# Optimization experiments

Measured on AMD Instinct MI355X. Metric: run time of the kernel, lower is better.

Reference implementation:

```python
import math
import jax
import jax.numpy as jnp
from jax import lax

D_MODEL = 1024
BATCH = 32
SEQ = 256
DEPTH = 2
DEC_BATCH = 2
DEC_SEQ = 1024
PAST_LEN = 512

GRID_W = 64
D_FF = 2816
N_MOD = 9
NORM_EPS = 1e-6
CHUNK = 128
D_SSM = 256
SSM_HEADS = 4
SSM_HEAD_DIM = 64
SSM_STATE = 128
SSM_GROUPS = 2
SSM_CONV = 3
SSM_CONV_CH = D_SSM + 2 * SSM_GROUPS * SSM_STATE
SSM_IN = D_SSM + SSM_CONV_CH + 2 * SSM_HEADS
D_HY = 256
HY_ORDER = 2
HY_CONV = 3
HY_BANDS = 16
HY_EMB = 1 + 2 * HY_BANDS
HY_HIDDEN = 64
HY_FAST_DECAY = 0.3
HY_SLOW_DECAY = 1.5
HY_TARGET = 1e-2
HY_IN = (HY_ORDER + 1) * D_HY
HY_FILT = 2 * HY_ORDER * D_HY
D_RET = 256
RET_HEADS = 4
RET_HEAD_DIM = 64
RET_IN = 4 * D_RET
ATT_HEADS = 4
ATT_KV_HEADS = 2
HEAD_DIM = 64
D_ATT = ATT_HEADS * HEAD_DIM
ATT_IN = D_ATT + 2 * ATT_KV_HEADS * HEAD_DIM
WINDOW = 128
ATT_BLOCK = 128
ROPE_BASE = 10000.0

D_MIX = D_SSM + D_HY + D_RET + D_ATT
D_IN = SSM_IN + HY_IN + RET_IN + ATT_IN


def rmsnorm(x, w):
    xf = x.astype(jnp.float32)
    y = xf * lax.rsqrt(jnp.mean(xf * xf, axis=-1, keepdims=True) + NORM_EPS)
    return y.astype(x.dtype) * w


def modulate(x, shift, scale):
    return x * (1 + scale) + shift


def swiglu(h, w_in, w_out):
    gate, up = jnp.split(h @ w_in, 2, axis=-1)
    return (jax.nn.silu(gate) * up) @ w_out


def centred_conv(x, w, b):
    k, l = w.shape[0], x.shape[1]
    half = k // 2
    xp = jnp.pad(x, ((0, 0), (half, half), (0, 0)))
    out = xp[:, 0:l] * w[0]
    for i in range(1, k):
        out = out + xp[:, i:i + l] * w[i]
    return out + b


def chunked_scan(q, k, v, log_a, s0):
    f32 = jnp.float32
    b, l, h, n = q.shape
    p = v.shape[-1]
    nc = l // CHUNK
    qc = q.astype(f32).reshape(b, nc, CHUNK, h, n)
    kc = k.astype(f32).reshape(b, nc, CHUNK, h, n)
    vc = v.astype(f32).reshape(b, nc, CHUNK, h, p)
    cum = jnp.cumsum(log_a.astype(f32).reshape(b, nc, CHUNK, h), axis=2)
    mask = jnp.tril(jnp.ones((CHUNK, CHUNK), dtype=bool))[None, None, :, :, None]
    seg = cum[:, :, :, None, :] - cum[:, :, None, :, :]
    decay = jnp.exp(jnp.where(mask, seg, -jnp.inf))
    scores = jnp.einsum('bcihn,bcjhn->bcijh', qc, kc) * decay
    y_intra = jnp.einsum('bcijh,bcjhp->bcihp', scores, vc)
    tail = jnp.exp(cum[:, :, -1:, :] - cum)
    inc = jnp.einsum('bcjhn,bcjh,bcjhp->bchnp', kc, tail, vc)
    chunk_decay = jnp.exp(cum[:, :, -1, :])

    def step(s, inp):
        d, dinc = inp
        return d[..., None, None] * s + dinc, s

    s_final, s_prev = lax.scan(step, s0.astype(f32), (jnp.moveaxis(chunk_decay, 1, 0), jnp.moveaxis(inc, 1, 0)))
    s_prev = jnp.moveaxis(s_prev, 0, 1)
    y_inter = jnp.einsum('bcihn,bcih,bchnp->bcihp', qc, jnp.exp(cum), s_prev)
    y = (y_intra + y_inter).reshape(b, l, h, p).astype(v.dtype)
    return y, s_final


def bidir_scan(q, k_f, k_b, v, la_f, la_b, s0):
    y_f, s_f = chunked_scan(q, k_f, v, la_f, s0[:, 0])
    fl = lambda a: jnp.flip(a, axis=1)
    y_b, s_b = chunked_scan(fl(q), fl(k_b), fl(v), fl(la_b), s0[:, 1])
    return y_f + fl(y_b), jnp.stack([s_f, s_b], axis=1)


def ssd_mixer(u, conv_w, conv_b, dt_bias, a_log, d_skip, norm_w, s0):
    b, l, _ = u.shape
    z = u[..., :D_SSM]
    xbc = jax.nn.silu(centred_conv(u[..., D_SSM:D_SSM + SSM_CONV_CH], conv_w, conv_b))
    dt_raw = u[..., D_SSM + SSM_CONV_CH:].reshape(b, l, 2, SSM_HEADS)
    xs = xbc[..., :D_SSM].reshape(b, l, SSM_HEADS, SSM_HEAD_DIM)
    gs = SSM_GROUPS * SSM_STATE
    rep = SSM_HEADS // SSM_GROUPS
    bm = jnp.repeat(xbc[..., D_SSM:D_SSM + gs].reshape(b, l, SSM_GROUPS, SSM_STATE), rep, axis=2)
    cm = jnp.repeat(xbc[..., D_SSM + gs:].reshape(b, l, SSM_GROUPS, SSM_STATE), rep, axis=2)
    dt = jax.nn.softplus(dt_raw.astype(jnp.float32) + dt_bias.astype(jnp.float32))
    log_a = dt * (-jnp.exp(a_log.astype(jnp.float32)))
    k_f = bm * dt[:, :, 0, :, None]
    k_b = bm * dt[:, :, 1, :, None]
    y, s = bidir_scan(cm, k_f, k_b, xs, log_a[:, :, 0], log_a[:, :, 1], s0)
    y = (y + d_skip[:, None] * xs).reshape(b, l, D_SSM)
    return rmsnorm(y * jax.nn.silu(z), norm_w), s


def hyena_filters(l, w1, b1, w2, b2, w3, freq):
    f32 = jnp.float32
    pos = jnp.arange(l, dtype=f32)
    t = pos / (l - 1)
    bands = jnp.linspace(1e-4, HY_BANDS - 1, HY_BANDS, dtype=f32)
    ang = (2.0 * math.pi / l) * pos[:, None] * bands[None, :]
    feats = jnp.concatenate([t[:, None], jnp.cos(ang), -jnp.sin(ang)], axis=-1)
    fr = freq.astype(f32)
    h = jnp.sin(fr * (feats @ w1.astype(f32) + b1.astype(f32)))
    h = jnp.sin(fr * (h @ w2.astype(f32) + b2.astype(f32)))
    h = (h @ w3.astype(f32)).reshape(l, 2, HY_ORDER, D_HY)
    max_decay = math.log(HY_TARGET) / HY_FAST_DECAY
    min_decay = math.log(HY_TARGET) / HY_SLOW_DECAY
    deltas = jnp.abs(jnp.linspace(min_decay, max_decay, D_HY, dtype=f32))
    h = h * jnp.exp(-t[:, None] * deltas[None, :])[:, None, None, :]
    h_fwd, h_bwd = h[:, 0], h[:, 1]
    return jnp.concatenate([h_fwd, jnp.zeros((1, HY_ORDER, D_HY), f32), h_bwd[:0:-1]], axis=0)


def fft_long_conv(z, kern, d_bias):
    l = z.shape[1]
    zf = z.astype(jnp.float32)
    zk = jnp.fft.rfft(zf, n=2 * l, axis=1)
    kk = jnp.fft.rfft(kern, axis=0)
    y = jnp.fft.irfft(zk * kk[None], n=2 * l, axis=1)[:, :l]
    return (y + zf * d_bias.astype(jnp.float32)).astype(z.dtype)


def hyena_mixer(u, conv_w, conv_b, w1, b1, w2, b2, w3, freq, d_bias):
    l = u.shape[1]
    uc = centred_conv(u, conv_w, conv_b)
    v, x1, x2 = jnp.split(uc, 3, axis=-1)
    kern = hyena_filters(l, w1, b1, w2, b2, w3, freq)
    z = x1 * fft_long_conv(v, kern[:, 0], d_bias[0])
    z = x2 * fft_long_conv(z, kern[:, 1], d_bias[1])
    return z


def retention_mixer(u, decay_logit, gn_w, s0):
    b, l, _ = u.shape
    q, k, v, g = jnp.split(u, 4, axis=-1)
    hs = lambda a: a.reshape(b, l, RET_HEADS, RET_HEAD_DIM)
    q, k, v = hs(q), hs(k) * RET_HEAD_DIM ** -0.5, hs(v)
    log_g = jax.nn.log_sigmoid(decay_logit.astype(jnp.float32))
    la_f = jnp.broadcast_to(log_g[0], (b, l, RET_HEADS))
    la_b = jnp.broadcast_to(log_g[1], (b, l, RET_HEADS))
    y, s = bidir_scan(q, k, k, v, la_f, la_b, s0)
    yf = y.astype(jnp.float32)
    mu = jnp.mean(yf, axis=-1, keepdims=True)
    var = jnp.mean(jnp.square(yf - mu), axis=-1, keepdims=True)
    yn = ((yf - mu) * lax.rsqrt(var + NORM_EPS)).reshape(b, l, D_RET).astype(u.dtype) * gn_w
    return yn * jax.nn.silu(g), s


def axial_rope(x):
    l = x.shape[1]
    n_rows = l // GRID_W
    rows = jnp.repeat(jnp.arange(n_rows, dtype=jnp.float32), GRID_W)
    cols = jnp.tile(jnp.arange(GRID_W, dtype=jnp.float32), n_rows)
    nf = HEAD_DIM // 4
    inv = ROPE_BASE ** (-jnp.arange(nf, dtype=jnp.float32) / nf)

    def rot(xh, pos):
        ang = pos[:, None] * inv[None, :]
        c = jnp.cos(ang)[None, :, None, :]
        s = jnp.sin(ang)[None, :, None, :]
        x1 = xh[..., :nf].astype(jnp.float32)
        x2 = xh[..., nf:].astype(jnp.float32)
        return jnp.concatenate([x1 * c - x2 * s, x1 * s + x2 * c], axis=-1)

    half = HEAD_DIM // 2
    return jnp.concatenate([rot(x[..., :half], rows), rot(x[..., half:], cols)], axis=-1).astype(x.dtype)


def context_attention(q, k, v, sink):
    b, l = q.shape[:2]
    g = ATT_HEADS // ATT_KV_HEADS
    nb = l // ATT_BLOCK
    qb = q.reshape(b, nb, ATT_BLOCK, ATT_KV_HEADS, g, HEAD_DIM)
    sink_l = sink.astype(jnp.float32).reshape(ATT_KV_HEADS, g)[None, :, :, None, None]
    scale = HEAD_DIM ** -0.5

    def block(i):
        qi = lax.dynamic_index_in_dim(qb, i, axis=1, keepdims=False)
        s = jnp.einsum('bqkgd,bskd->bkgqs', qi, k).astype(jnp.float32) * scale
        s = jnp.concatenate([jnp.broadcast_to(sink_l, s.shape[:-1] + (1,)), s], axis=-1)
        p = jax.nn.softmax(s, axis=-1)[..., 1:].astype(v.dtype)
        return jnp.einsum('bkgqs,bskd->bqkgd', p, v)

    o = lax.map(block, jnp.arange(nb))
    return jnp.moveaxis(o, 0, 1).reshape(b, l, D_ATT)


def latent_attention(q, k, v, ck, cv, sink):
    b, l = q.shape[:2]
# ... rest of the reference not shown
```

## Files before the change

### kernel.hip

```cpp
#include <hip/hip_runtime.h>
#include <hip/hip_cooperative_groups.h>
#include <cstdio>
#include <cstdint>
namespace cg = cooperative_groups;

#ifndef MK_EN
#define MK_EN 0xFFFF
#endif
#define EN(b) ((MK_EN >> (b)) & 1)
#ifndef MK_KEEP
#define MK_KEEP 0x3F
#endif
#ifndef MK_REP
#define MK_REP 0
#endif
#define REP(b) ((MK_REP >> (b)) & 1)
#ifndef MK_MULTI
#define MK_MULTI 0
#endif

#define GAS __attribute__((address_space(1)))
#define LAS __attribute__((address_space(3)))
typedef unsigned short bf16;
typedef float f32x4 __attribute__((ext_vector_type(4)));
// ... 211 lines not shown
constexpr int DIN = 3336, DINP = 3584;
constexpr int U_Z = 0, U_XBC = 256, U_DT = 1024, U_HY = 1032, U_RET = 1800, U_ATT = 2824;
constexpr float EPS = 1e-6f;
constexpr int NPHASE = 25;

constexpr size_t MiB = 1u << 20;
constexpr size_t WS_CTL = 0, CTL_ZERO_BYTES = 65536;
constexpr int CW_BAR = 4096;
constexpr size_t WS_MOD = 1 * MiB;
constexpr size_t WS_HK = 2 * MiB, HK_LAYER = 6 * MiB, HK1024_OFF = 1310720;
constexpr size_t WS_W = 14 * MiB, W_LAYER = 42 * MiB;
constexpr size_t W_IN0 = 0, W_IN1 = 11 * MiB, W_OUT0 = 22 * MiB, W_OUT1 = 22 * MiB + 5767168, W_MI = 33 * MiB, W_MO = 40 * MiB;
constexpr size_t WS_H = 98 * MiB;
constexpr size_t WS_YMIX = 118 * MiB;
constexpr size_t WS_UA = 138 * MiB;
constexpr size_t WS_XBC = 208 * MiB;
constexpr size_t WS_SCAL = 223 * MiB;
constexpr size_t WS_QK = 238 * MiB;
constexpr size_t WS_YS = 253 * MiB;
constexpr size_t WS_YR = 273 * MiB;
constexpr size_t WS_Z1 = 293 * MiB;
constexpr size_t WS_APC = 303 * MiB;
constexpr size_t WS_APL = 320 * MiB;
constexpr size_t WS_END = 335 * MiB;
constexpr size_t APC_ML = (size_t)8192 * 4 * 2 * 64 * 4, APL_ML = (size_t)2048 * 4 * 7 * 64 * 4;

constexpr size_t O_Y = 0, O_CK = 10485760, O_CV = 12582912, O_SSD = 14680064, O_RET = 18874368;

constexpr int LDS_BYTES = 147456;

struct Args { const float* in[35]; float* out; unsigned char* ws; int ph_lo, ph_hi; };
typedef const __attribute__((address_space(4))) unsigned char* kargp_t;
__device__ __forceinline__ unsigned long long karg_u64(int off) { asm volatile("" : "+s"(off)); kargp_t kp = (kargp_t)__builtin_amdgcn_kernarg_segment_ptr(); return *(const __attribute__((address_space(4))) unsigned long long*)(kp + off); }
__device__ __forceinline__ int karg_i32(int off) { asm volatile("" : "+s"(off)); kargp_t kp = (kargp_t)__builtin_amdgcn_kernarg_segment_ptr(); return *(const __attribute__((address_space(4))) int*)(kp + off); }
#define INP(i) ((const float*)(const GAS float*)karg_u64(8 * (i)))
#define AOUT() ((float*)(GAS float*)karg_u64(8 * 35))
#define AWS() ((unsigned char*)(GAS unsigned char*)karg_u64(8 * 36))


#define LDS_WAIT() asm volatile("s_waitcnt lgkmcnt(0)" ::: "memory")
__device__ __forceinline__ float bf2f(unsigned short b) { return __uint_as_float(((unsigned)b) << 16); }
__device__ __forceinline__ unsigned f2bf(float f) { unsigned u = __float_as_uint(f); return (u + 0x7fffu + ((u >> 16) & 1u)) >> 16; }
__device__ __forceinline__ unsigned pk2(float lo, float hi) { return f2bf(lo) | (f2bf(hi) << 16); }
__device__ __forceinline__ float wave_sum(float v) {
#pragma unroll
    for (int o = 1; o < 64; o <<= 1) v += __shfl_xor(v, o);
    return v;
}
__device__ __forceinline__ float siluf(float v) { return v / (1.0f + __expf(-v)); }
__device__ __forceinline__ void seq_info(int sq, int& L, int& base) { if (sq < 32) { L = 256; base = sq * 256; } else { L = 1024; base = TCTX + (sq - 32) * 1024; } }

__device__ __forceinline__ void transpose_item(const float* __restrict__ W, int K, int Nsrc, bf16* WT, int k0, int n0, int drow0, LAS float* scr, int lane) {
    const int nn = n0 + (lane & 31); const bool ok = nn < Nsrc;
#pragma unroll 8
    for (int i = 0; i < 32; ++i) { const int kk = 2 * i + (lane >> 5); scr[kk * 33 + (lane & 31)] = ok ? W[(size_t)(k0 + kk) * Nsrc + nn] : 0.f; }
    LDS_WAIT();
    const int c = lane & 7;
#pragma unroll
    for (int j = 0; j < 4; ++j) { const int n = (lane >> 3) + 8 * j; const LAS float* s = scr + (8 * c) * 33 + n;
        u32x4 o; o.x = pk2(s[0 * 33], s[1 * 33]); o.y = pk2(s[2 * 33], s[3 * 33]); o.z = pk2(s[4 * 33], s[5 * 33]); o.w = pk2(s[6 * 33], s[7 * 33]);
        *(u32x4*)(WT + (size_t)(drow0 + n) * K + k0 + 8 * c) = o; }
    LDS_WAIT();
}

__device__ __forceinline__ void phase0(unsigned char* lds, int tid, int lane, int wave, int G) {
    const int bid = blockIdx.x;
    float* fl = (float*)lds;
    {
        const float* cc = INP(6); const float* cctx = INP(7); const float* wmod = INP(8); const float* bmod = INP(9);
        float* mod = (float*)(AWS() + WS_MOD);
        float* sc = fl;
        float* red = fl + 3072;
        for (int i = tid; i < 3072; i += NTHR) { const int ci = i >> 10, k = i & 1023; const float v = ci == 0 ? cctx[k] : cc[(ci - 1) * 1024 + k]; sc[i] = siluf(v); }
        __syncthreads();
        for (int it = bid; it < 288; it += G) {
            const int l = it / 144, col = (it % 144) * 64 + lane;
            const float* wp = wmod + ((size_t)l * 1024 + wave * 128) * 9216 + col;
            float a0 = 0.f, a1 = 0.f, a2 = 0.f;
#pragma unroll 8
            for (int k = 0; k < 128; ++k) { const float w = wp[(size_t)k * 9216]; const int kk = wave * 128 + k; a0 += sc[kk] * w; a1 += sc[1024 + kk] * w; a2 += sc[2048 + kk] * w; }
            red[(wave * 3 + 0) * 64 + lane] = a0; red[(wave * 3 + 1) * 64 + lane] = a1; red[(wave * 3 + 2) * 64 + lane] = a2;
            __syncthreads();
            if (tid < 192) { const int ci = tid >> 6, ln = tid & 63; float s = bmod[l * 9216 + (it % 144) * 64 + ln];
#pragma unroll
                for (int w = 0; w < 8; ++w) s += red[(w * 3 + ci) * 64 + ln];
                mod[((size_t)l * 3 + ci) * 9216 + (it % 144) * 64 + ln] = s; }
            __syncthreads();
        }
    }
    __syncthreads();
    {
        float* feats = fl;
        float* h1 = fl + 512;
        float* h2 = fl + 1024;
        const float MIN_DECAY = -3.0701134573253945f, MAX_DECAY = -15.350567286626973f;
        for (int it = bid; it < 320; it += G) {
            const int l = it / 160, r = it % 160; const int L = r < 32 ? 256 : 1024; const int pg = r < 32 ? r : r - 32;
            const float* w1 = INP(23) + l * 33 * 64; const float* b1 = INP(24) + l * 64; const float* w2 = INP(25) + l * 64 * 64; const float* b2 = INP(26) + l * 64;
            const float* w3 = INP(27) + (size_t)l * 64 * 1024; const float* fr = INP(28) + l * 64; const float* hb = INP(29) + l * 512;
            float* Hk = (float*)(AWS() + WS_HK + (size_t)l * HK_LAYER + (L == 256 ? 0 : HK1024_OFF));
            if (tid < 8 * 33) { const int pl = tid / 33, j = tid % 33; const float pos = (float)(pg * 8 + pl); float f;
                if (j == 0) f = pos / (float)(L - 1);
                else { const int b = (j - 1) & 15; const float band = 1e-4f + (float)b * ((15.0f - 1e-4f) / 15.0f); const float ang = (6.283185307179586f / (float)L) * pos * band; f = j <= 16 ? cosf(ang) : -sinf(ang); }
                feats[pl * 36 + j] = f; }
            __syncthreads();
            { const int pl = tid >> 6, j = tid & 63; float s = b1[j];
                for (int k = 0; k < 33; ++k) s += feats[pl * 36 + k] * w1[k * 64 + j];
                h1[pl * 64 + j] = sinf(fr[j] * s); }
            __syncthreads();
            { const int pl = tid >> 6, j = tid & 63; float s = b2[j];
                for (int k = 0; k < 64; ++k) s += h1[pl * 64 + k] * w2[k * 64 + j];
                h2[pl * 64 + j] = sinf(fr[j] * s); }
            __syncthreads();
#pragma unroll
            for (int cc = 0; cc < 2; ++cc) {
                const int col = tid + cc * 512;
                float acc[8];
#pragma unroll
                for (int p = 0; p < 8; ++p) acc[p] = 0.f;
                for (int k = 0; k < 64; ++k) { const float w = w3[k * 1024 + col];
#pragma unroll
                    for (int p = 0; p < 8; ++p) acc[p] += h2[p * 64 + k] * w; }
                const int c = col & 255, o = (col >> 8) & 1, dir = col >> 9;
                const float delta = fabsf(MIN_DECAY + (float)c * ((MAX_DECAY - MIN_DECAY) / 255.0f));
                float* Ho = Hk + (size_t)o * (2 * L - 1) * 256 + c;
#pragma unroll
                for (int p = 0; p < 8; ++p) { const int pos = pg * 8 + p; const float t = (float)pos / (float)(L - 1);
                    float v = acc[p] * __expf(-t * delta);
                    if (dir == 0) { if (pos == 0) v += hb[o * 256 + c]; Ho[(size_t)(L - 1 + pos) * 256] = v; }
                    else if (pos > 0) Ho[(size_t)(L - 1 - pos) * 256] = v; }
            }
            __syncthreads();
        }
    }
    __syncthreads();
    {
        LAS float* scr = (LAS float*)((LAS unsigned char*)lds + wave * 16384);
        const int gw = bid * NWAVES + wave, NGW = G * NWAVES;
        constexpr int I_IN = 16 * 176, I_OUT = 44 * 32, I_MI = 16 * 112, I_MO = 16 * 32, I_LAYER = 2 * I_IN + 2 * I_OUT + I_MI + I_MO;
        for (int it = gw; it < 2 * I_LAYER; it += NGW) {
            const int l = it / I_LAYER; int r = it % I_LAYER;
            unsigned char* wl = AWS() + WS_W + (size_t)l * W_LAYER;
            if (r < 2 * I_IN) { const int f = r / I_IN; r %= I_IN; const int kb = r / 176, nb = r % 176, n0 = nb * 32;
                const int isup = n0 >= DFF, ff = isup ? n0 - DFF : n0; const int drow0 = (ff >> 7) * 256 + isup * 128 + (ff & 127);
                transpose_item(INP(11) + (size_t)(l * 2 + f) * 1024 * 5632, 1024, 5632, (bf16*)(wl + (f ? W_IN1 : W_IN0)), kb * 64, n0, drow0, scr, lane); continue; }
            r -= 2 * I_IN;
            if (r < 2 * I_OUT) { const int f = r / I_OUT; r %= I_OUT; const int kb = r / 32, nb = r % 32;
                transpose_item(INP(12) + (size_t)(l * 2 + f) * 2816 * 1024, 2816, 1024, (bf16*)(wl + (f ? W_OUT1 : W_OUT0)), kb * 64, nb * 32, nb * 32, scr, lane); continue; }
            r -= 2 * I_OUT;
            if (r < I_MI) { const int kb = r / 112, nb = r % 112;
                transpose_item(INP(13) + (size_t)l * 1024 * DIN, 1024, DIN, (bf16*)(wl + W_MI), kb * 64, nb * 32, nb * 32, scr, lane); continue; }
            r -= I_MI;
            { const int kb = r / 32, nb = r % 32;
                transpose_item(INP(14) + (size_t)l * 1024 * 1024, 1024, 1024, (bf16*)(wl + W_MO), kb * 64, nb * 32, nb * 32, scr, lane); }
        }
    }
}

__device__ __forceinline__ void prep_phase(const float* xc, const float* xl, const float* nw, const float* modl, int p, bf16* H, int gw, int NGW, int lane) {
    f32x4 wv[4];
#pragma unroll
    for (int j = 0; j < 4; ++j) wv[j] = *(const f32x4*)(nw + 4 * lane + 256 * j);
    for (int row = gw; row < TT; row += NGW) {
        const float* x = (row < TCTX ? xc : xl) + (size_t)row * D;
        const int cidx = row < TCTX ? 0 : 1 + ((row - TCTX) >> 10);
        const float* sh = modl + (size_t)cidx * 9216 + (3 * p) * 1024; const float* sc = sh + 1024;
        f32x4 v[4]; float ss = 0.f;
#pragma unroll
        for (int j = 0; j < 4; ++j) { v[j] = *(const f32x4*)(x + 4 * lane + 256 * j); ss += (v[j].x * v[j].x + v[j].y * v[j].y) + (v[j].z * v[j].z + v[j].w * v[j].w); }
        const float rstd = rsqrtf(wave_sum(ss) * (1.0f / D) + EPS);
#pragma unroll
        for (int j = 0; j < 4; ++j) { const f32x4 s1 = *(const f32x4*)(sc + 4 * lane + 256 * j), s0 = *(const f32x4*)(sh + 4 * lane + 256 * j);
            const f32x4 y = (v[j] * rstd * wv[j]) * (s1 + 1.0f) + s0;
            u32x2 o; o.x = pk2(y.x, y.y); o.y = pk2(y.z, y.w);
            *(u32x2*)(H + (size_t)row * D + 4 * lane + 256 * j) = o; }
    }
}

__device__ __forceinline__ void m1_phase(int li, int gw, int NGW, int lane) {
    const bf16* U = (const bf16*)(AWS() + WS_UA);
    bf16* XBC = (bf16*)(AWS() + WS_XBC); float* QK = (float*)(AWS() + WS_QK);
    const float* cw = INP(15) + li * 3 * 768; const float* cb = INP(16) + li * 768;
    const float* qw = INP(32) + li * 64; const float* kw = INP(33) + li * 64;
    const float qwl = qw[lane], kwl = kw[lane];
    const int hf = lane >> 5, ri = lane & 31, fi = ri & 15;
    const float inv = exp2f(-(float)fi * (13.287712379549449f / 16.0f));
    for (int tok = gw; tok < TT; tok += NGW) {
        int sq, pos, L;
        if (tok < TCTX) { sq = tok >> 8; pos = tok & 255; L = 256; } else { sq = 32 + ((tok - TCTX) >> 10); pos = (tok - TCTX) & 1023; L = 1024; }
        const bf16* ur = U + (size_t)tok * DINP;
#pragma unroll
        for (int i = 0; i < 12; ++i) { const int ch = lane + 64 * i;
            const float c0 = bf2f(ur[U_XBC + ch]);
            const float cm = pos > 0 ? bf2f(ur[U_XBC + ch - DINP]) : 0.f;
            const float cp = pos < L - 1 ? bf2f(ur[U_XBC + ch + DINP]) : 0.f;
            const float v = cb[ch] + cw[ch] * cm + cw[768 + ch] * c0 + cw[1536 + ch] * cp;
            XBC[(size_t)tok * 768 + ch] = (bf16)f2bf(siluf(v)); }
        float sn = 0.f, cs = 1.f;
        if (sq >= 32) { const float pv = hf ? (float)(pos & 63) : (float)(pos >> 6); sincosf(pv * inv, &sn, &cs); }
#pragma unroll
        for (int h = 0; h < 6; ++h) {
            const float x = bf2f(ur[U_ATT + h * 64 + lane]);
            const float ss = wave_sum(x * x);
            float y = x * rsqrtf(ss * (1.0f / 64.0f) + EPS) * (h < 4 ? qwl : kwl);
            if (h >= 4 && sq < 32) AOUT()[O_CK + ((((size_t)sq * 2 + li) * 256 + pos) * 2 + (h - 4)) * 64 + lane] = y;
            if (sq >= 32) { const float yp = __shfl_xor(y, 16); y = (ri < 16) ? y * cs - yp * sn : yp * sn + y * cs; }
            QK[(size_t)tok * 384 + h * 64 + lane] = y;
        }
        if (sq < 32) {
#pragma unroll
            for (int kv = 0; kv < 2; ++kv) AOUT()[O_CV + ((((size_t)sq * 2 + li) * 256 + pos) * 2 + kv) * 64 + lane] = bf2f(ur[U_ATT + 384 + kv * 64 + lane]);
        }
    }
}

__device__ __forceinline__ void ssd_scalars(int li, int gw, int NGW, int lane) {
    const bf16* U = (const bf16*)(AWS() + WS_UA); float* SCG = (float*)(AWS() + WS_SCAL);
    for (int job = gw; job < 640; job += NGW) {
        const int cg = job >> 2, h = job & 3;
        const float dtb_f = INP(17)[(li * 2 + 0) * 4 + h], dtb_b = INP(17)[(li * 2 + 1) * 4 + h], an_f = -__expf(INP(18)[(li * 2 + 0) * 4 + h]), an_b = -__expf(INP(18)[(li * 2 + 1) * 4 + h]);
        const bf16* up = U + ((size_t)cg * 64 + lane) * DINP + U_DT + h;
        const float xf = bf2f(up[0]) + dtb_f, xb = bf2f(up[4]) + dtb_b;
        const float dtf = xf > 20.f ? xf : log1pf(__expf(xf)), dtbk = xb > 20.f ? xb : log1pf(__expf(xb));
        float cf = dtf * an_f, rc = dtbk * an_b;
#pragma unroll
        for (int o = 1; o < 64; o <<= 1) { const float t1 = __shfl_up(cf, o), t2 = __shfl_down(rc, o); if (lane >= o) cf += t1; if (lane + o < 64) rc += t2; }
        const float cfl = __shfl(cf, 63), rc0 = __shfl(rc, 0);
        float* o = SCG + (size_t)job * 576;
        o[lane] = cf; o[64 + lane] = rc; o[128 + lane] = dtf; o[192 + lane] = dtbk;
        o[256 + lane] = dtf * __expf(cfl - cf); o[320 + lane] = dtbk * __expf(rc0 - rc);
        o[384 + lane] = __expf(cf); o[448 + lane] = __expf(rc);
        if (lane == 0) { o[512] = __expf(cfl); o[513] = __expf(rc0); o[514] = 0.f; o[515] = 0.f; }
    }
}

typedef short sbf16x8 __attribute__((ext_vector_type(8)));
typedef float sf32x16 __attribute__((ext_vector_type(16)));
#define SC_MFMA(a, b, c) __builtin_amdgcn_mfma_f32_32x32x16_bf16((a), (b), (c), 0, 0, 0)
template <int N, bool SSD>
__device__ __forceinline__ void cscan_item(int li, int sq, int h, int pass, unsigned char* lds, int tid, int lane, int wave) {
    constexpr int RS = N + 8, TS = 72;
    constexpr int O_CQ = 0, O_BK = O_CQ + 64 * RS * 2, O_BKT = O_BK + 64 * RS * 2, O_VT = O_BKT + N * TS * 2, O_VWT = O_VT + 64 * TS * 2, O_ST = O_VWT + 64 * TS * 2,
                  O_YX = O_ST + 64 * RS * 2, O_SC = O_YX + 16384;
    static_assert(O_SC + 4096 <= 131072, "chunk scan LDS");
    constexpr int GR = 2 * (N / 8) + 8, R = (64 * GR) / NTHR;
    static_assert((64 * GR) % NTHR == 0, "chunk loader");
    int L, base; seq_info(sq, L, base);
    const int nch = L >> 6, g = h >> 1;
    const bf16* src = SSD ? (const bf16*)(AWS() + WS_XBC) : (const bf16*)(AWS() + WS_UA);
    const int sstr = SSD ? 768 : DINP;
    const int qoff = SSD ? 512 + g * 128 : U_RET + h * 64, koff = SSD ? 256 + g * 128 : U_RET + 256 + h * 64, voff = SSD ? h * 64 : U_RET + 512 + h * 64;
    float* Yout = (float*)(AWS() + (SSD ? WS_YS : WS_YR)) + (size_t)pass * TT * 256;
    const float* SCG = (const float*)(AWS() + WS_SCAL) + ((size_t)(base >> 6) * 4 + h) * 576;
    float* sc = (float*)(lds + O_SC);
    const int r = lane & 31, hh = lane >> 5;
    const bool has_state = SSD || wave < 4;
    const int nt = SSD ? (wave & 3) : (wave & 1), pt_s = SSD ? (wave >> 2) : ((wave >> 1) & 1);
    const int it = wave & 1, pt = (wave >> 1) & 1, kh = wave >> 2;
    uint4 pre[R]; f32x4 scv = (f32x4){0.f, 0.f, 0.f, 0.f}; float wj = 0.f;
    __syncthreads();
    if (!SSD) {
        const float d0 = INP(30)[(li * 2 + 0) * 4 + h], d1 = INP(30)[(li * 2 + 1) * 4 + h];
        const float lgf = -log1pf(__expf(-d0)), lgb = -log1pf(__expf(-d1));
        if (tid < 64) { const float cf = (float)(tid + 1) * lgf, rc = (float)(64 - tid) * lgb;
            sc[tid] = cf; sc[64 + tid] = rc; sc[128 + tid] = 0.125f; sc[192 + tid] = 0.125f;
// ... 411 lines not shown
        const unsigned x = xb_xcc_id();
        __builtin_amdgcn_s_waitcnt(0);
        unsigned nloc = st[0], nx = st[1];
        if (nloc == 0u) { xcd_barrier_complete(bar, x, nloc, nx); st[0] = nloc; st[1] = nx; }
        const unsigned old = xb_add(&bar[XB_XSUB(x)], 1u);
        const unsigned gen = old / nloc;
        if (old + 1u == (gen + 1u) * nloc) {
            __builtin_amdgcn_fence(__ATOMIC_RELEASE, "agent");
            asm volatile("s_waitcnt vmcnt(0)" ::: "memory");
            const unsigned og = xb_add(&bar[XB_TOP], 1u);
            const unsigned tg = og / nx;
            if (og + 1u == (tg + 1u) * nx) xb_add(&bar[XB_TOPGEN], 1u);
            else XB_SPIN(xb_ld(&bar[XB_TOPGEN]) == tg, bar);
            __builtin_amdgcn_fence(__ATOMIC_ACQUIRE, "agent");
            xb_add(&bar[XB_XGEN(x)], 1u);
            asm volatile("s_waitcnt vmcnt(0)" ::: "memory");
        } else {
            XB_SPIN(xb_ld(&bar[XB_XGEN(x)]) == gen, bar);
            __builtin_amdgcn_fence(__ATOMIC_ACQUIRE, "agent");
            asm volatile("s_waitcnt vmcnt(0)" ::: "memory");
        }
    }
    __syncthreads();
}

__device__ __forceinline__ int dq_next(unsigned* ctr, volatile int* slot, int tid) {
    __syncthreads();
    if (tid == 0) *slot = (int)__hip_atomic_fetch_add(ctr, 1u, __ATOMIC_RELAXED, __HIP_MEMORY_SCOPE_AGENT);
    __syncthreads();
    return *slot;
}

__global__ void __launch_bounds__(NTHR, 2) mk_fwd(Args a) {
    extern __shared__ __attribute__((aligned(16))) unsigned char lds[];
    const int ph_hi = karg_i32(8 * 37 + 4);
    if (threadIdx.x < 64) ((volatile LAS unsigned*)((LAS unsigned char*)lds + 131072))[threadIdx.x] = 0u;
    __syncthreads();
    if (!MK_MULTI && threadIdx.x == 0) (void)xb_add((unsigned*)(AWS() + WS_CTL) + CW_BAR + XB_XCNT(xb_xcc_id()), 1u);
    for (int ph = karg_i32(8 * 37); ph < ph_hi; ++ph) {
        int nrep = 1;
        if (MK_REP) { const int k = (ph - 1) % 12;
            if (ph == 0) nrep += REP(0);
            else if (ph < NPHASE) nrep += (k == 0 || k == 3 || k == 9) ? REP(1) : (k == 1 || k == 10) ? REP(2) : (k == 2 || k == 8 || k == 11) ? REP(3) : k == 4 ? REP(4) : k == 5 ? REP(5) : k == 6 ? REP(6) : REP(7); }
        for (int rep = 0; rep < nrep; ++rep) {
        int tid = threadIdx.x; asm volatile("" : "+v"(tid));
        int G = gridDim.x, bid = blockIdx.x; asm volatile("" : "+s"(G), "+s"(bid));
        const int lane = tid & 63, wave = __builtin_amdgcn_readfirstlane(tid >> 6);
        const int gw = bid * NWAVES + wave, NGW = G * NWAVES;
        unsigned* ctl = (unsigned*)(AWS() + WS_CTL);
        volatile int* qslot = (volatile int*)(lds + 131072 + 64);
        float* xbuf = AOUT() + O_Y;
        if (rep) xcd_barrier((unsigned*)(AWS() + WS_CTL) + CW_BAR, (volatile LAS unsigned*)((LAS unsigned char*)lds + 131072 + 128));
        if (ph == 0) {
            if (EN(0)) phase0(lds, tid, lane, wave, G);
        } else if (ph == NPHASE) {
            float* o = AOUT();
#define ZERO_OUT(i, lo, hi) if (!((MK_KEEP >> (i)) & 1)) for (size_t e = (size_t)(lo) + (size_t)bid * NTHR + tid; e < (size_t)(hi); e += (size_t)G * NTHR) o[e] = 0.f;
            ZERO_OUT(0, 0, 8388608) ZERO_OUT(1, 8388608, 10485760) ZERO_OUT(2, 10485760, 12582912) ZERO_OUT(3, 12582912, 14680064) ZERO_OUT(4, 14680064, 18874368) ZERO_OUT(5, 18874368, 20971520)
        } else {
            const int li = (ph - 1) / 12, k = (ph - 1) % 12;
            const float* modl = (const float*)(AWS() + WS_MOD) + (size_t)li * 3 * 9216;
            unsigned char* wl = AWS() + WS_W + (size_t)li * W_LAYER;
            const bool first = (li == 0 && k <= 2);
            const float* xc = first ? INP(0) : xbuf;
            const float* xl = first ? INP(1) - (size_t)TCTX * D : xbuf;
            if (k == 0 || k == 3 || k == 9) {
                const int p = k == 0 ? 0 : (k == 3 ? 1 : 2);
                if (EN(1)) prep_phase(xc, xl, INP(10) + (li * 3 + p) * 1024, modl, p, (bf16*)(AWS() + WS_H), gw, NGW, lane);
            } else if (k == 1 || k == 10) {
                pg8::Gemm g{(const bf16*)(AWS() + WS_H), (const bf16*)(wl + (k == 1 ? W_IN0 : W_IN1)), TT, 2 * DFF, D};
                pg8::StaticOrder S; S.init(TT, 2 * DFF, G, bid);
                pg8::EpiSwiglu E{(bf16*)(AWS() + WS_UA), DFF};
                if (EN(2)) pg8::gemm_phase<pg8::EpiSwiglu, pg8::StaticOrder, true, true>((LAS unsigned char*)lds, g, S, E, tid);
            } else if (k == 2 || k == 8 || k == 11) {
                const bool mix = (k == 8);
                pg8::Gemm g{(const bf16*)(AWS() + (mix ? WS_YMIX : WS_UA)), (const bf16*)(wl + (mix ? W_MO : (k == 2 ? W_OUT0 : W_OUT1))), TT, D, mix ? D : DFF};
                pg8::StaticOrder S; S.init(TT, D, G, bid);
                const int gi = k == 2 ? 2 : (k == 8 ? 5 : 8);
                pg8::EpiResid E{xc, xl, (rep + 1 < nrep) ? (float*)(AWS() + WS_XBC) : xbuf, modl + gi * 1024, mix ? 1.0f : 0.5f};
                if (EN(3)) pg8::gemm_phase<pg8::EpiResid, pg8::StaticOrder, true, true>((LAS unsigned char*)lds, g, S, E, tid);
            } else if (k == 4) {
                pg8::Gemm g{(const bf16*)(AWS() + WS_H), (const bf16*)(wl + W_MI), TT, DINP, D};
                pg8::StaticOrder S; S.init(TT, DINP, G, bid);
                pg8::EpiBf16 E{(bf16*)(AWS() + WS_UA), DINP};
                if (EN(4)) pg8::gemm_phase<pg8::EpiBf16, pg8::StaticOrder, true, true>((LAS unsigned char*)lds, g, S, E, tid);
            } else if (k == 5) {
                if (EN(5)) { m1_phase(li, gw, NGW, lane); ssd_scalars(li, gw, NGW, lane); }
            } else if (k == 6) {
                for (;;) {
                    int it = dq_next(ctl + ph + 32 * rep, qslot, threadIdx.x);
                    if (it >= 1344) break;
                    int tid = threadIdx.x, li = (ph - 1) / 12; asm volatile("" : "+v"(tid)); asm volatile("" : "+s"(li));
                    const int lane = tid & 63, wave = __builtin_amdgcn_readfirstlane(tid >> 6);
                    if (it < 16) { for (int rr = 0; rr <= REP(8); ++rr) cscan_item<128, true>(li, 32 + ((it >> 2) & 1), it & 3, it >> 3, lds, tid, lane, wave); continue; } it -= 16;
                    if (it < 16) { for (int rr = 0; rr <= REP(9); ++rr) cscan_item<64, false>(li, 32 + ((it >> 2) & 1), it & 3, it >> 3, lds, tid, lane, wave); continue; } it -= 16;
                    if (it < 64) { if (EN(9)) hyena_mfma_item<0>(li, 1, it, 0, lds, tid, lane, wave); continue; } it -= 64;
                    if (it < 224) { const int kt = it % 7, r = it / 7, qb = r & 7, kvh = (r >> 3) & 1, b = r >> 4;
                        if ((kt == 4 && qb == 0) || (kt == 6 && qb == 7)) continue;
                        for (int rr = 0; rr <= REP(10); ++rr) attn_mfma_item(li, 32 + b, kvh, qb, kt, lds, tid, lane, wave); continue; } it -= 224;
                    if (it < 256) { for (int rr = 0; rr <= REP(8); ++rr) cscan_item<128, true>(li, it >> 3, (it >> 1) & 3, it & 1, lds, tid, lane, wave); continue; } it -= 256;
                    if (it < 256) { for (int rr = 0; rr <= REP(9); ++rr) cscan_item<64, false>(li, it >> 3, (it >> 1) & 3, it & 1, lds, tid, lane, wave); continue; } it -= 256;
                    if (it < 256) { for (int rr = 0; rr <= REP(10); ++rr) attn_mfma_item(li, it >> 3, (it >> 2) & 1, (it >> 1) & 1, it & 1, lds, tid, lane, wave); continue; } it -= 256;
                    if (EN(9)) hyena_mfma_item<0>(li, 0, it >> 2, it & 3, lds, tid, lane, wave);
                }
            } else if (k == 7) {
                for (;;) {
                    int it = dq_next(ctl + ph + 32 * rep, qslot, threadIdx.x);
                    if (it >= 1600) break;
                    int tid = threadIdx.x, li = (ph - 1) / 12; asm volatile("" : "+v"(tid)); asm volatile("" : "+s"(li));
                    const int lane = tid & 63, wave = __builtin_amdgcn_readfirstlane(tid >> 6);
                    if (it < 64) { if (EN(10)) hyena_mfma_item<1>(li, 1, it, 0, lds, tid, lane, wave); continue; } it -= 64;
                    if (it < 256) { if (EN(10)) hyena_mfma_item<1>(li, 0, it >> 2, it & 3, lds, tid, lane, wave); continue; } it -= 256;
                    for (int rr = 0; rr <= REP(12); ++rr) finalize_token(li, it * 8 + wave, lane);
                }
            }
        }
        }
        if (ph + 1 < ph_hi) {
            if (ph == 0) cg::this_grid().sync();
            else xcd_barrier((unsigned*)(AWS() + WS_CTL) + CW_BAR, (volatile LAS unsigned*)((LAS unsigned char*)lds + 131072 + 128));
        }
    }

}

extern "C" void kernel_launch(void* const* d_in, const int* in_sizes, int n_in, void* d_out, int out_size, void* d_ws, size_t ws_size, hipStream_t stream) {
    static int grid = 0;
    if (grid == 0) {
        if (n_in != 35 || ws_size < WS_END) { fprintf(stderr, "kernel_launch: unexpected n_in %d / ws %zu\n", n_in, ws_size); grid = -1; return; }
        int dev = 0, cus = 0, per_cu = 0;
        hipGetDevice(&dev);
        hipDeviceGetAttribute(&cus, hipDeviceAttributeMultiprocessorCount, dev);
        if (hipFuncSetAttribute((const void*)mk_fwd, hipFuncAttributeMaxDynamicSharedMemorySize, LDS_BYTES) != hipSuccess) { fprintf(stderr, "kernel_launch: hipFuncSetAttribute failed\n"); grid = -1; return; }
        if (hipOccupancyMaxActiveBlocksPerMultiprocessor(&per_cu, (const void*)mk_fwd, NTHR, LDS_BYTES) != hipSuccess || per_cu < 1) { fprintf(stderr, "kernel_launch: occupancy query says %d\n", per_cu); per_cu = 1; }
        (void)hipGetLastError();
        if (per_cu > 1) per_cu = 1;
        grid = cus * per_cu;
    }
    if (grid < 0) return;
    hipMemsetAsync((char*)d_ws + WS_CTL, 0, CTL_ZERO_BYTES, stream);
    Args a{};
    for (int i = 0; i < 35; ++i) a.in[i] = (const float*)d_in[i];
    a.out = (float*)d_out; a.ws = (unsigned char*)d_ws;
#if MK_MULTI
    for (int ph = 0; ph < NPHASE; ++ph) { a.ph_lo = ph; a.ph_hi = ph + 1; hipLaunchKernelGGL(mk_fwd, dim3(grid), dim3(NTHR), LDS_BYTES, stream, a); }
#else
    a.ph_lo = 0; a.ph_hi = NPHASE + (MK_KEEP != 0x3F ? 1 : 0);
    void* args[] = {&a};
    hipError_t e = hipLaunchCooperativeKernel((const void*)mk_fwd, dim3(grid), dim3(NTHR), args, LDS_BYTES, stream);
    if (e != hipSuccess) fprintf(stderr, "cooperative launch failed: %s (grid %d)\n", hipGetErrorString(e), grid);
#endif
}
```

Measured before the change: 1.850 ms.

## Dynamic-queue phase0, overlap weight transposes with GEMMs, vectorize conv/qk-norm

Phase 0 now pulls its modulation GEMV, Hyena filter and weight-transpose work from the dynamic work queue rather than running three fixed block-strided loops with barriers between them. Most weight transposes move out of phase 0 and run on spare blocks (bid >= 160) during the layer-0 residual GEMM phases. The GEMV, the depthwise conv and the QK-norm/RoPE token loop are vectorized to 4-wide loads, and the transpose loads are batched into registers. finalize_token is taken out of the queue and run as a static loop ahead of the Hyena items. The risks are that the overlapped transposes compete with GEMM blocks for bandwidth, and that weights needed by a later phase may not be transposed by then if G <= 160.

```diff
diff --git a/kernel.hip b/kernel.hip
--- a/kernel.hip
+++ b/kernel.hip
@@ -287,8 +287,11 @@
 
 __device__ __forceinline__ void transpose_item(const float* __restrict__ W, int K, int Nsrc, bf16* WT, int k0, int n0, int drow0, LAS float* scr, int lane) {
     const int nn = n0 + (lane & 31); const bool ok = nn < Nsrc;
-#pragma unroll 8
-    for (int i = 0; i < 32; ++i) { const int kk = 2 * i + (lane >> 5); scr[kk * 33 + (lane & 31)] = ok ? W[(size_t)(k0 + kk) * Nsrc + nn] : 0.f; }
+    float tv[32];
+#pragma unroll
+    for (int i = 0; i < 32; ++i) { const int kk = 2 * i + (lane >> 5); tv[i] = ok ? W[(size_t)(k0 + kk) * Nsrc + nn] : 0.f; }
+#pragma unroll
+    for (int i = 0; i < 32; ++i) { const int kk = 2 * i + (lane >> 5); scr[kk * 33 + (lane & 31)] = tv[i]; }
     LDS_WAIT();
     const int c = lane & 7;
 #pragma unroll
@@ -298,97 +301,94 @@
     LDS_WAIT();
 }
 
-__device__ __forceinline__ void phase0(unsigned char* lds, int tid, int lane, int wave, int G) {
-    const int bid = blockIdx.x;
+__device__ __forceinline__ void transpose_jobs(int lo, int hi, int gwl, int ngwl, unsigned char* lds, int lane, int wave) {
+    LAS float* scr = (LAS float*)((LAS unsigned char*)lds + wave * 16384);
+    constexpr int I_IN = 16 * 176, I_OUT = 44 * 32, I_MI = 16 * 112, I_MO = 16 * 32, I_LAYER = 2 * I_IN + 2 * I_OUT + I_MI + I_MO;
+    for (int it = lo + gwl; it < hi; it += ngwl) {
+        const int l = it / I_LAYER; int r = it % I_LAYER;
+        unsigned char* wl = AWS() + WS_W + (size_t)l * W_LAYER;
+        int f = 0;
+        if (r >= I_IN + I_OUT + I_MI + I_MO) { r -= I_IN + I_OUT + I_MI + I_MO; f = 1; }
+        else if (r >= I_IN + I_OUT) {
+            r -= I_IN + I_OUT;
+            if (r < I_MI) { const int kb = r / 112, nb = r % 112;
+                transpose_item(INP(13) + (size_t)l * 1024 * DIN, 1024, DIN, (bf16*)(wl + W_MI), kb * 64, nb * 32, nb * 32, scr, lane); }
+            else { r -= I_MI; const int kb = r / 32, nb = r % 32;
+                transpose_item(INP(14) + (size_t)l * 1024 * 1024, 1024, 1024, (bf16*)(wl + W_MO), kb * 64, nb * 32, nb * 32, scr, lane); }
+            continue; }
+        if (r < I_IN) { const int kb = r / 176, nb = r % 176, n0 = nb * 32;
+            const int isup = n0 >= DFF, ff = isup ? n0 - DFF : n0; const int drow0 = (ff >> 7) * 256 + isup * 128 + (ff & 127);
+            transpose_item(INP(11) + (size_t)(l * 2 + f) * 1024 * 5632, 1024, 5632, (bf16*)(wl + (f ? W_IN1 : W_IN0)), kb * 64, n0, drow0, scr, lane); }
+        else { r -= I_IN; const int kb = r / 32, nb = r % 32;
+            transpose_item(INP(12) + (size_t)(l * 2 + f) * 2816 * 1024, 2816, 1024, (bf16*)(wl + (f ? W_OUT1 : W_OUT0)), kb * 64, nb * 32, nb * 32, scr, lane); }
+    }
+}
+
+__device__ __forceinline__ void p0_gemv_item(int it, unsigned char* lds, int tid, int lane, int wave) {
+    const float* cc = INP(6); const float* cctx = INP(7); const float* wmod = INP(8); const float* bmod = INP(9);
+    float* mod = (float*)(AWS() + WS_MOD);
+    float* sc = (float*)lds;
+    float* red = sc + 3072;
+    __syncthreads();
+    for (int i = tid; i < 3072; i += NTHR) { const int ci = i >> 10, k = i & 1023; const float v = ci == 0 ? cctx[k] : cc[(ci - 1) * 1024 + k]; sc[i] = siluf(v); }
+    __syncthreads();
+    const int l = it / 36, col = (it % 36) * 256 + 4 * lane;
+    const float* wp = wmod + ((size_t)l * 1024 + wave * 128) * 9216 + col;
+    f32x4 a0 = (f32x4){0.f, 0.f, 0.f, 0.f}, a1 = a0, a2 = a0;
+#pragma unroll 16
+    for (int k = 0; k < 128; ++k) { const f32x4 w = *(const f32x4*)(wp + (size_t)k * 9216); const int kk = wave * 128 + k; a0 += w * sc[kk]; a1 += w * sc[1024 + kk]; a2 += w * sc[2048 + kk]; }
+    *(f32x4*)(red + (wave * 3 + 0) * 256 + 4 * lane) = a0; *(f32x4*)(red + (wave * 3 + 1) * 256 + 4 * lane) = a1; *(f32x4*)(red + (wave * 3 + 2) * 256 + 4 * lane) = a2;
+    __syncthreads();
+    for (int o = tid; o < 768; o += NTHR) { const int ci = o >> 8, cl = o & 255; float sum = bmod[l * 9216 + (it % 36) * 256 + cl];
+#pragma unroll
+        for (int w = 0; w < 8; ++w) sum += red[(w * 3 + ci) * 256 + cl];
+        mod[((size_t)l * 3 + ci) * 9216 + (it % 36) * 256 + cl] = sum; }
+}
+__device__ __forceinline__ void p0_filter_item(int it, unsigned char* lds, int tid) {
     float* fl = (float*)lds;
-    {
-        const float* cc = INP(6); const float* cctx = INP(7); const float* wmod = INP(8); const float* bmod = INP(9);
-        float* mod = (float*)(AWS() + WS_MOD);
-        float* sc = fl;
-        float* red = fl + 3072;
-        for (int i = tid; i < 3072; i += NTHR) { const int ci = i >> 10, k = i & 1023; const float v = ci == 0 ? cctx[k] : cc[(ci - 1) * 1024 + k]; sc[i] = siluf(v); }
-        __syncthreads();
-        for (int it = bid; it < 288; it += G) {
-            const int l = it / 144, col = (it % 144) * 64 + lane;
-            const float* wp = wmod + ((size_t)l * 1024 + wave * 128) * 9216 + col;
-            float a0 = 0.f, a1 = 0.f, a2 = 0.f;
+    float* feats = fl;
+    float* h1 = fl + 512;
+    float* h2 = fl + 1024;
+    const float MIN_DECAY = -3.0701134573253945f, MAX_DECAY = -15.350567286626973f;
+    const int l = it / 160, r = it % 160; const int L = r < 32 ? 256 : 1024; const int pg = r < 32 ? r : r - 32;
+    const float* w1 = INP(23) + l * 33 * 64; const float* b1 = INP(24) + l * 64; const float* w2 = INP(25) + l * 64 * 64; const float* b2 = INP(26) + l * 64;
+    const float* w3 = INP(27) + (size_t)l * 64 * 1024; const float* fr = INP(28) + l * 64; const float* hb = INP(29) + l * 512;
+    float* Hk = (float*)(AWS() + WS_HK + (size_t)l * HK_LAYER + (L == 256 ? 0 : HK1024_OFF));
+    __syncthreads();
+    if (tid < 8 * 33) { const int pl = tid / 33, j = tid % 33; const float pos = (float)(pg * 8 + pl); float f;
+        if (j == 0) f = pos / (float)(L - 1);
+        else { const int b = (j - 1) & 15; const float band = 1e-4f + (float)b * ((15.0f - 1e-4f) / 15.0f); const float ang = (6.283185307179586f / (float)L) * pos * band; f = j <= 16 ? cosf(ang) : -sinf(ang); }
+        feats[pl * 36 + j] = f; }
+    __syncthreads();
+    { const int pl = tid >> 6, j = tid & 63; float sacc = b1[j];
+        for (int k = 0; k < 33; ++k) sacc += feats[pl * 36 + k] * w1[k * 64 + j];
+        h1[pl * 64 + j] = sinf(fr[j] * sacc); }
+    __syncthreads();
+    { const int pl = tid >> 6, j = tid & 63; float sacc = b2[j];
 #pragma unroll 8
-            for (int k = 0; k < 128; ++k) { const float w = wp[(size_t)k * 9216]; const int kk = wave * 128 + k; a0 += sc[kk] * w; a1 += sc[1024 + kk] * w; a2 += sc[2048 + kk] * w; }
-            red[(wave * 3 + 0) * 64 + lane] = a0; red[(wave * 3 + 1) * 64 + lane] = a1; red[(wave * 3 + 2) * 64 + lane] = a2;
-            __syncthreads();
-            if (tid < 192) { const int ci = tid >> 6, ln = tid & 63; float s = bmod[l * 9216 + (it % 144) * 64 + ln];
-#pragma unroll
-                for (int w = 0; w < 8; ++w) s += red[(w * 3 + ci) * 64 + ln];
-                mod[((size_t)l * 3 + ci) * 9216 + (it % 144) * 64 + ln] = s; }
-            __syncthreads();
-        }
-    }
-    __syncthreads();
-    {
-        float* feats = fl;
-        float* h1 = fl + 512;
-        float* h2 = fl + 1024;
-        const float MIN_DECAY = -3.0701134573253945f, MAX_DECAY = -15.350567286626973f;
-        for (int it = bid; it < 320; it += G) {
-            const int l = it / 160, r = it % 160; const int L = r < 32 ? 256 : 1024; const int pg = r < 32 ? r : r - 32;
-            const float* w1 = INP(23) + l * 33 * 64; const float* b1 = INP(24) + l * 64; const float* w2 = INP(25) + l * 64 * 64; const float* b2 = INP(26) + l * 64;
-            const float* w3 = INP(27) + (size_t)l * 64 * 1024; const float* fr = INP(28) + l * 64; const float* hb = INP(29) + l * 512;
-            float* Hk = (float*)(AWS() + WS_HK + (size_t)l * HK_LAYER + (L == 256 ? 0 : HK1024_OFF));
-            if (tid < 8 * 33) { const int pl = tid / 33, j = tid % 33; const float pos = (float)(pg * 8 + pl); float f;
-                if (j == 0) f = pos / (float)(L - 1);
-                else { const int b = (j - 1) & 15; const float band = 1e-4f + (float)b * ((15.0f - 1e-4f) / 15.0f); const float ang = (6.283185307179586f / (float)L) * pos * band; f = j <= 16 ? cosf(ang) : -sinf(ang); }
-                feats[pl * 36 + j] = f; }
-            __syncthreads();
-            { const int pl = tid >> 6, j = tid & 63; float s = b1[j];
-                for (int k = 0; k < 33; ++k) s += feats[pl * 36 + k] * w1[k * 64 + j];
-                h1[pl * 64 + j] = sinf(fr[j] * s); }
-            __syncthreads();
-            { const int pl = tid >> 6, j = tid & 63; float s = b2[j];
-                for (int k = 0; k < 64; ++k) s += h1[pl * 64 + k] * w2[k * 64 + j];
-                h2[pl * 64 + j] = sinf(fr[j] * s); }
-            __syncthreads();
-#pragma unroll
-            for (int cc = 0; cc < 2; ++cc) {
-                const int col = tid + cc * 512;
-                float acc[8];
-#pragma unroll
-                for (int p = 0; p < 8; ++p) acc[p] = 0.f;
-                for (int k = 0; k < 64; ++k) { const float w = w3[k * 1024 + col];
-#pragma unroll
-                    for (int p = 0; p < 8; ++p) acc[p] += h2[p * 64 + k] * w; }
-                const int c = col & 255, o = (col >> 8) & 1, dir = col >> 9;
-                const float delta = fabsf(MIN_DECAY + (float)c * ((MAX_DECAY - MIN_DECAY) / 255.0f));
-                float* Ho = Hk + (size_t)o * (2 * L - 1) * 256 + c;
-#pragma unroll
-                for (int p = 0; p < 8; ++p) { const int pos = pg * 8 + p; const float t = (float)pos / (float)(L - 1);
-                    float v = acc[p] * __expf(-t * delta);
-                    if (dir == 0) { if (pos == 0) v += hb[o * 256 + c]; Ho[(size_t)(L - 1 + pos) * 256] = v; }
-                    else if (pos > 0) Ho[(size_t)(L - 1 - pos) * 256] = v; }
-            }
-            __syncthreads();
-        }
-    }
-    __syncthreads();
-    {
-        LAS float* scr = (LAS float*)((LAS unsigned char*)lds + wave * 16384);
-        const int gw = bid * NWAVES + wave, NGW = G * NWAVES;
-        constexpr int I_IN = 16 * 176, I_OUT = 44 * 32, I_MI = 16 * 112, I_MO = 16 * 32, I_LAYER = 2 * I_IN + 2 * I_OUT + I_MI + I_MO;
-        for (int it = gw; it < 2 * I_LAYER; it += NGW) {
-            const int l = it / I_LAYER; int r = it % I_LAYER;
-            unsigned char* wl = AWS() + WS_W + (size_t)l * W_LAYER;
-            if (r < 2 * I_IN) { const int f = r / I_IN; r %= I_IN; const int kb = r / 176, nb = r % 176, n0 = nb * 32;
-                const int isup = n0 >= DFF, ff = isup ? n0 - DFF : n0; const int drow0 = (ff >> 7) * 256 + isup * 128 + (ff & 127);
-                transpose_item(INP(11) + (size_t)(l * 2 + f) * 1024 * 5632, 1024, 5632, (bf16*)(wl + (f ? W_IN1 : W_IN0)), kb * 64, n0, drow0, scr, lane); continue; }
-            r -= 2 * I_IN;
-            if (r < 2 * I_OUT) { const int f = r / I_OUT; r %= I_OUT; const int kb = r / 32, nb = r % 32;
-                transpose_item(INP(12) + (size_t)(l * 2 + f) * 2816 * 1024, 2816, 1024, (bf16*)(wl + (f ? W_OUT1 : W_OUT0)), kb * 64, nb * 32, nb * 32, scr, lane); continue; }
-            r -= 2 * I_OUT;
-            if (r < I_MI) { const int kb = r / 112, nb = r % 112;
-                transpose_item(INP(13) + (size_t)l * 1024 * DIN, 1024, DIN, (bf16*)(wl + W_MI), kb * 64, nb * 32, nb * 32, scr, lane); continue; }
-            r -= I_MI;
-            { const int kb = r / 32, nb = r % 32;
-                transpose_item(INP(14) + (size_t)l * 1024 * 1024, 1024, 1024, (bf16*)(wl + W_MO), kb * 64, nb * 32, nb * 32, scr, lane); }
-        }
+        for (int k = 0; k < 64; ++k) sacc += h1[pl * 64 + k] * w2[k * 64 + j];
+        h2[pl * 64 + j] = sinf(fr[j] * sacc); }
+    __syncthreads();
+    float acc[2][8];
+#pragma unroll
+    for (int cc = 0; cc < 2; ++cc)
+#pragma unroll
+        for (int p = 0; p < 8; ++p) acc[cc][p] = 0.f;
+#pragma unroll 8
+    for (int k = 0; k < 64; ++k) { const float wa = w3[k * 1024 + tid], wb = w3[k * 1024 + 512 + tid];
+#pragma unroll
+        for (int p = 0; p < 8; ++p) { const float hv = h2[p * 64 + k]; acc[0][p] += hv * wa; acc[1][p] += hv * wb; } }
+#pragma unroll
+    for (int cc = 0; cc < 2; ++cc) {
+        const int col = tid + cc * 512;
+        const int c = col & 255, o = (col >> 8) & 1, dir = col >> 9;
+        const float delta = fabsf(MIN_DECAY + (float)c * ((MAX_DECAY - MIN_DECAY) / 255.0f));
+        float* Ho = Hk + (size_t)o * (2 * L - 1) * 256 + c;
+#pragma unroll
+        for (int p = 0; p < 8; ++p) { const int pos = pg * 8 + p; const float t = (float)pos / (float)(L - 1);
+            float v = acc[cc][p] * __expf(-t * delta);
+            if (dir == 0) { if (pos == 0) v += hb[o * 256 + c]; Ho[(size_t)(L - 1 + pos) * 256] = v; }
+            else if (pos > 0) Ho[(size_t)(L - 1 - pos) * 256] = v; }
     }
 }
 
@@ -416,36 +416,54 @@
     const bf16* U = (const bf16*)(AWS() + WS_UA);
     bf16* XBC = (bf16*)(AWS() + WS_XBC); float* QK = (float*)(AWS() + WS_QK);
     const float* cw = INP(15) + li * 3 * 768; const float* cb = INP(16) + li * 768;
-    const float* qw = INP(32) + li * 64; const float* kw = INP(33) + li * 64;
-    const float qwl = qw[lane], kwl = kw[lane];
-    const int hf = lane >> 5, ri = lane & 31, fi = ri & 15;
-    const float inv = exp2f(-(float)fi * (13.287712379549449f / 16.0f));
+    f32x4 w0[3], w1[3], w2[3], wb[3];
+#pragma unroll
+    for (int i = 0; i < 3; ++i) { const int ch = 256 * i + 4 * lane; w0[i] = *(const f32x4*)(cw + ch); w1[i] = *(const f32x4*)(cw + 768 + ch); w2[i] = *(const f32x4*)(cw + 1536 + ch); wb[i] = *(const f32x4*)(cb + ch); }
+    const int dl = 4 * (lane & 15);
+    const f32x4 qw4 = *(const f32x4*)(INP(32) + li * 64 + dl), kw4 = *(const f32x4*)(INP(33) + li * 64 + dl);
+    const int hfd = (lane & 15) >> 3;
+    const bool lowhalf = ((lane & 7) < 4);
+    float inv[4];
+#pragma unroll
+    for (int e = 0; e < 4; ++e) inv[e] = exp2f(-(float)((dl + e) & 15) * (13.287712379549449f / 16.0f));
     for (int tok = gw; tok < TT; tok += NGW) {
         int sq, pos, L;
         if (tok < TCTX) { sq = tok >> 8; pos = tok & 255; L = 256; } else { sq = 32 + ((tok - TCTX) >> 10); pos = (tok - TCTX) & 1023; L = 1024; }
         const bf16* ur = U + (size_t)tok * DINP;
-#pragma unroll
-        for (int i = 0; i < 12; ++i) { const int ch = lane + 64 * i;
-            const float c0 = bf2f(ur[U_XBC + ch]);
-            const float cm = pos > 0 ? bf2f(ur[U_XBC + ch - DINP]) : 0.f;
-            const float cp = pos < L - 1 ? bf2f(ur[U_XBC + ch + DINP]) : 0.f;
-            const float v = cb[ch] + cw[ch] * cm + cw[768 + ch] * c0 + cw[1536 + ch] * cp;
-            XBC[(size_t)tok * 768 + ch] = (bf16)f2bf(siluf(v)); }
-        float sn = 0.f, cs = 1.f;
-        if (sq >= 32) { const float pv = hf ? (float)(pos & 63) : (float)(pos >> 6); sincosf(pv * inv, &sn, &cs); }
-#pragma unroll
-        for (int h = 0; h < 6; ++h) {
-            const float x = bf2f(ur[U_ATT + h * 64 + lane]);
-            const float ss = wave_sum(x * x);
-            float y = x * rsqrtf(ss * (1.0f / 64.0f) + EPS) * (h < 4 ? qwl : kwl);
-            if (h >= 4 && sq < 32) AOUT()[O_CK + ((((size_t)sq * 2 + li) * 256 + pos) * 2 + (h - 4)) * 64 + lane] = y;
-            if (sq >= 32) { const float yp = __shfl_xor(y, 16); y = (ri < 16) ? y * cs - yp * sn : yp * sn + y * cs; }
-            QK[(size_t)tok * 384 + h * 64 + lane] = y;
-        }
-        if (sq < 32) {
-#pragma unroll
-            for (int kv = 0; kv < 2; ++kv) AOUT()[O_CV + ((((size_t)sq * 2 + li) * 256 + pos) * 2 + kv) * 64 + lane] = bf2f(ur[U_ATT + 384 + kv * 64 + lane]);
-        }
+        const bool hasl = pos > 0, hasr = pos < L - 1;
+        u16x4 c0[3], cm[3], cp[3];
+#pragma unroll
+        for (int i = 0; i < 3; ++i) { const int ch = U_XBC + 256 * i + 4 * lane; c0[i] = *(const u16x4*)(ur + ch);
+            cm[i] = hasl ? *(const u16x4*)(ur + ch - DINP) : (u16x4){0, 0, 0, 0}; cp[i] = hasr ? *(const u16x4*)(ur + ch + DINP) : (u16x4){0, 0, 0, 0}; }
+        const u16x4 qa = *(const u16x4*)(ur + U_ATT + 4 * lane);
+        const u16x4 ka = (lane < 32) ? *(const u16x4*)(ur + U_ATT + 256 + 4 * lane) : (u16x4){0, 0, 0, 0};
+        const u16x4 va = (lane < 32) ? *(const u16x4*)(ur + U_ATT + 384 + 4 * lane) : (u16x4){0, 0, 0, 0};
+#pragma unroll
+        for (int i = 0; i < 3; ++i) { f32x4 v;
+#pragma unroll
+            for (int e = 0; e < 4; ++e) v[e] = siluf(wb[i][e] + w0[i][e] * bf2f(cm[i][e]) + w1[i][e] * bf2f(c0[i][e]) + w2[i][e] * bf2f(cp[i][e]));
+            u32x2 o; o.x = pk2(v[0], v[1]); o.y = pk2(v[2], v[3]); *(u32x2*)(XBC + (size_t)tok * 768 + 256 * i + 4 * lane) = o; }
+        float sn[4] = {0.f, 0.f, 0.f, 0.f}, cs[4] = {1.f, 1.f, 1.f, 1.f};
+        if (sq >= 32) { const float pv = hfd ? (float)(pos & 63) : (float)(pos >> 6);
+#pragma unroll
+            for (int e = 0; e < 4; ++e) sincosf(pv * inv[e], &sn[e], &cs[e]); }
+#pragma unroll
+        for (int part = 0; part < 2; ++part) {
+            const u16x4 raw = part ? ka : qa; const f32x4 nw4 = part ? kw4 : qw4;
+            f32x4 x = (f32x4){bf2f(raw[0]), bf2f(raw[1]), bf2f(raw[2]), bf2f(raw[3])};
+            float ss = (x[0] * x[0] + x[1] * x[1]) + (x[2] * x[2] + x[3] * x[3]);
+            ss += __shfl_xor(ss, 1); ss += __shfl_xor(ss, 2); ss += __shfl_xor(ss, 4); ss += __shfl_xor(ss, 8);
+            const float rs = rsqrtf(ss * (1.0f / 64.0f) + EPS);
+            f32x4 y = x * rs * nw4;
+            if (part == 1 && sq < 32 && lane < 32) *(f32x4*)(AOUT() + O_CK + ((((size_t)sq * 2 + li) * 256 + pos) * 2 + (lane >> 4)) * 64 + dl) = y;
+            if (sq >= 32) {
+#pragma unroll
+                for (int e = 0; e < 4; ++e) { const float yp = __shfl_xor(y[e], 4); y[e] = lowhalf ? y[e] * cs[e] - yp * sn[e] : yp * sn[e] + y[e] * cs[e]; }
+            }
+            if (part == 0) *(f32x4*)(QK + (size_t)tok * 384 + 4 * lane) = y;
+            else if (lane < 32) *(f32x4*)(QK + (size_t)tok * 384 + 256 + 4 * lane) = y;
+        }
+        if (sq < 32 && lane < 32) *(f32x4*)(AOUT() + O_CV + ((((size_t)sq * 2 + li) * 256 + pos) * 2 + (lane >> 4)) * 64 + dl) = (f32x4){bf2f(va[0]), bf2f(va[1]), bf2f(va[2]), bf2f(va[3])};
     }
 }
 
@@ -963,7 +981,16 @@
         float* xbuf = AOUT() + O_Y;
         if (rep) xcd_barrier((unsigned*)(AWS() + WS_CTL) + CW_BAR, (volatile LAS unsigned*)((LAS unsigned char*)lds + 131072 + 128));
         if (ph == 0) {
-            if (EN(0)) phase0(lds, tid, lane, wave, G);
+            for (;;) {
+                int it = dq_next(ctl + ph + 32 * rep, qslot, threadIdx.x);
+                if (it >= 72 + 320 + 528) break;
+                int tid = threadIdx.x; asm volatile("" : "+v"(tid));
+                const int lane = tid & 63, wave = __builtin_amdgcn_readfirstlane(tid >> 6);
+                if (it < 72) { p0_gemv_item(it, lds, tid, lane, wave); continue; } it -= 72;
+                if (it < 320) { p0_filter_item(it, lds, tid); continue; } it -= 320;
+                __syncthreads();
+                transpose_jobs(it * 8, it * 8 + 8, wave, 8, lds, lane, wave);
+            }
         } else if (ph == NPHASE) {
             float* o = AOUT();
 #define ZERO_OUT(i, lo, hi) if (!((MK_KEEP >> (i)) & 1)) for (size_t e = (size_t)(lo) + (size_t)bid * NTHR + tid; e < (size_t)(hi); e += (size_t)G * NTHR) o[e] = 0.f;
@@ -990,6 +1017,10 @@
                 const int gi = k == 2 ? 2 : (k == 8 ? 5 : 8);
                 pg8::EpiResid E{xc, xl, (rep + 1 < nrep) ? (float*)(AWS() + WS_XBC) : xbuf, modl + gi * 1024, mix ? 1.0f : 0.5f};
                 if (EN(3)) pg8::gemm_phase<pg8::EpiResid, pg8::StaticOrder, true, true>((LAS unsigned char*)lds, g, S, E, tid);
+                if (li == 0 && rep == 0 && bid >= 160 && G > 160) {
+                    const int lo = k == 2 ? 4224 : (k == 8 ? 10752 : 10752 + 4224), hi = k == 2 ? 10752 : (k == 8 ? 10752 + 4224 : 21504);
+                    transpose_jobs(lo, hi, (bid - 160) * NWAVES + wave, (G - 160) * NWAVES, lds, lane, wave);
+                }
             } else if (k == 4) {
                 pg8::Gemm g{(const bf16*)(AWS() + WS_H), (const bf16*)(wl + W_MI), TT, DINP, D};
                 pg8::StaticOrder S; S.init(TT, DINP, G, bid);
@@ -1015,14 +1046,15 @@
                     if (EN(9)) hyena_mfma_item<0>(li, 0, it >> 2, it & 3, lds, tid, lane, wave);
                 }
             } else if (k == 7) {
+                for (int rr = 0; rr <= REP(12); ++rr)
+                    for (int tok = gw; tok < TT; tok += NGW) finalize_token(li, tok, lane);
                 for (;;) {
                     int it = dq_next(ctl + ph + 32 * rep, qslot, threadIdx.x);
-                    if (it >= 1600) break;
+                    if (it >= 320) break;
                     int tid = threadIdx.x, li = (ph - 1) / 12; asm volatile("" : "+v"(tid)); asm volatile("" : "+s"(li));
                     const int lane = tid & 63, wave = __builtin_amdgcn_readfirstlane(tid >> 6);
                     if (it < 64) { if (EN(10)) hyena_mfma_item<1>(li, 1, it, 0, lds, tid, lane, wave); continue; } it -= 64;
-                    if (it < 256) { if (EN(10)) hyena_mfma_item<1>(li, 0, it >> 2, it & 3, lds, tid, lane, wave); continue; } it -= 256;
-                    for (int rr = 0; rr <= REP(12); ++rr) finalize_token(li, it * 8 + wave, lane);
+                    hyena_mfma_item<1>(li, 0, it >> 2, it & 3, lds, tid, lane, wave);
                 }
             }
         }
```

Measured after the change: 1.682 ms. -9.1%, faster.
